# Optimization experiments

Hardware: AMD Instinct MI355X
Metric: run time of the kernel (lower is better)

Reference implementation:

```python
import math
import jax, jax.numpy as jnp
from jax import lax

D_MODEL = 1024
BATCH = 4
SEQ = 4096
DEPTH = 4
DEC_BATCH = 128
DEC_SEQ = 4
PAST_LEN = 2048
PAGE_SIZE = 128

N_MIXERS = 3
N_A = (DEPTH + 2) // 3
N_B = (DEPTH + 1) // 3
N_C = DEPTH // 3
DEEPNORM_ALPHA = (2 * DEPTH) ** 0.25
DEEPNORM_BETA = (8 * DEPTH) ** -0.25
LN_EPS = 1e-5
NORM_EPS = 1e-6
D_FF = 2816
PLE_DIM = 256
A_CHUNK = 128
A_INNER = 2 * D_MODEL
A_GROUPS = 16
A_GROUP_DIM = A_INNER // A_GROUPS
GDN_H = 8
GDN_DK = D_MODEL // GDN_H
GDN_DV = D_MODEL // GDN_H
GDN_WK = GDN_H * GDN_DK
GDN_WV = GDN_H * GDN_DV
GDN_QKV = 2 * GDN_WK + GDN_WV
GDN_PROJ = GDN_QKV + GDN_WV + 2 * GDN_H
GDN_CONV = 4
GDN_CHUNK = 64
NSA_H = 16
NSA_DH = D_MODEL // NSA_H
NSA_G = 4
NSA_HG = NSA_H // NSA_G
NSA_L_CMP = 32
NSA_L_SLC = 64
NSA_CMP_PER_SLC = NSA_L_SLC // NSA_L_CMP
NSA_N_SEL = 16
NSA_WINDOW = 512
NSA_WIN_QBLK = 128
NSA_SEL_ROWS = 128
NSA_CMP_HID = 256
NSA_Q = NSA_H * NSA_DH
NSA_KV = NSA_G * NSA_DH
NSA_PROJ = NSA_Q + 6 * NSA_KV + 3 * NSA_H
NSA_FORCE = 100.0
NEG_INF = -1e30
NUM_BUCKETS = 32
MAX_DISTANCE = 128


def layer_norm(x, g, b):
    xf = x.astype(jnp.float32)
    mu = xf.mean(-1, keepdims=True)
    var = jnp.square(xf - mu).mean(-1, keepdims=True)
    y = (xf - mu) * lax.rsqrt(var + LN_EPS) * g.astype(jnp.float32) + b.astype(jnp.float32)
    return y.astype(x.dtype)


def rms_norm(x, g):
    xf = x.astype(jnp.float32)
    return xf * lax.rsqrt(jnp.square(xf).mean(-1, keepdims=True) + NORM_EPS) * g.astype(jnp.float32)


def l2_normalize(x):
    xf = x.astype(jnp.float32)
    return (xf * lax.rsqrt(jnp.square(xf).sum(-1, keepdims=True) + NORM_EPS)).astype(x.dtype)


def post_norm(x, y, g, b):
    return layer_norm(DEEPNORM_ALPHA * x + y, g, b)


def swiglu(x, w_up, w_down):
    a, b = jnp.split(x @ w_up, 2, axis=-1)
    return (jax.nn.silu(a) * b) @ w_down


def masked_softmax(logits, mask, axis=-1):
    p = jax.nn.softmax(jnp.where(mask, logits, NEG_INF), axis=axis)
    return jnp.where(mask, p, 0.0)


def t5_bucket(dist):
    n = jnp.maximum(dist, 0)
    max_exact = NUM_BUCKETS // 2
    nf = jnp.maximum(n, 1).astype(jnp.float32)
    large = max_exact + (jnp.log(nf / max_exact) / math.log(MAX_DISTANCE / max_exact)
                         * (NUM_BUCKETS - max_exact)).astype(jnp.int32)
    large = jnp.minimum(large, NUM_BUCKETS - 1)
    return jnp.where(n < max_exact, n, large)


def t5_bias(tab, dist):
    return tab.astype(jnp.float32)[t5_bucket(dist)]


def chunk_mlp_mixer(x, w_in, ln_g, ln_b, w_s, b_s, w_out):
    B, T, _ = x.shape
    h = jax.nn.gelu(x @ w_in)
    u, v = h[..., :A_INNER], h[..., A_INNER:]
    v = layer_norm(v, ln_g, ln_b)
    n_chunks = -(-T // A_CHUNK)
    vb = jnp.pad(v, ((0, 0), (0, n_chunks * A_CHUNK - T), (0, 0)))
    vb = vb.reshape(B, n_chunks, A_CHUNK, A_GROUPS, A_GROUP_DIM)
    causal = jnp.tril(jnp.ones((A_CHUNK, A_CHUNK), bool))
    w_causal = jnp.where(causal, w_s, 0.0)
    s = jnp.einsum('gts,bnsgd->bntgd', w_causal, vb) + b_s.T[:, :, None]
    s = s.reshape(B, n_chunks * A_CHUNK, A_INNER)[:, :T]
    return (u * s) @ w_out, v


def gated_delta_chunked(q, k, v, g, beta, s0):
    B, T, H, _ = q.shape
    DV = v.shape[-1]
    C = min(GDN_CHUNK, T)
    n = -(-T // C)
    pad = n * C - T

    def blocks(a):
        a = jnp.pad(a, [(0, 0), (0, pad)] + [(0, 0)] * (a.ndim - 2))
        a = a.reshape((B, n, C) + a.shape[2:])
        return jnp.moveaxis(a, (1, 3), (0, 2)).astype(jnp.float32)

    qc, kc, vc, gc, bc = blocks(q), blocks(k), blocks(v), blocks(g), blocks(beta)
    gcum = jnp.cumsum(gc, axis=-1)
    incl = jnp.tril(jnp.ones((C, C), bool))
    strict = jnp.tril(jnp.ones((C, C), bool), -1)
    diff = gcum[..., :, None] - gcum[..., None, :]
    decay = jnp.where(incl, jnp.exp(jnp.where(incl, diff, 0.0)), 0.0)
    kbeta = kc * bc[..., None]
    a_mat = jnp.where(strict, jnp.einsum('nbhid,nbhjd->nbhij', kbeta, kc) * decay, 0.0)
    eye = jnp.eye(C, dtype=jnp.float32)
    t_inv = lax.linalg.triangular_solve(a_mat + eye, jnp.broadcast_to(eye, a_mat.shape),
                                        left_side=True, lower=True, unit_diagonal=True)
    u = t_inv @ (vc * bc[..., None])
    w = t_inv @ (kbeta * jnp.exp(gcum)[..., None])
    qk = jnp.where(incl, jnp.einsum('nbhid,nbhjd->nbhij', qc, kc) * decay, 0.0)

    def step(s, inp):
        q_i, k_i, u_i, w_i, g_i, qk_i = inp
        v_new = u_i - w_i @ s
        o_i = (q_i * jnp.exp(g_i)[..., None]) @ s + qk_i @ v_new
        g_last = g_i[..., -1:]
        s = s * jnp.exp(g_last)[..., None] + jnp.einsum(
            'bhcd,bhce->bhde', k_i * jnp.exp(g_last - g_i)[..., None], v_new)
        return s, o_i

    s_final, o = lax.scan(step, s0.astype(jnp.float32), (qc, kc, u, w, gcum, qk))
    o = jnp.moveaxis(o, (0, 2), (1, 3)).reshape(B, n * C, H, DV)[:, :T]
    return o, s_final.astype(s0.dtype)


def gated_deltanet_mixer(x, conv_buf, s0, w_in, conv_w, a_log, dt_bias, norm_g, w_out):
    B, T, _ = x.shape
    proj = x @ w_in
    qkv = proj[..., :GDN_QKV]
    z = proj[..., GDN_QKV:GDN_QKV + GDN_WV]
    b_logit = proj[..., GDN_QKV + GDN_WV:GDN_QKV + GDN_WV + GDN_H]
    a_logit = proj[..., GDN_QKV + GDN_WV + GDN_H:]
    xc = jnp.concatenate([conv_buf.astype(qkv.dtype), qkv], axis=1)
    conv = xc[:, 0:T] * conv_w[0]
    for j in range(1, GDN_CONV):
        conv = conv + xc[:, j:j + T] * conv_w[j]
    qkv = jax.nn.silu(conv)
    new_buf = xc[:, -(GDN_CONV - 1):]
    q = l2_normalize(qkv[..., :GDN_WK].reshape(B, T, GDN_H, GDN_DK)) * (GDN_DK ** -0.5)
    k = l2_normalize(qkv[..., GDN_WK:2 * GDN_WK].reshape(B, T, GDN_H, GDN_DK))
    v = qkv[..., 2 * GDN_WK:].reshape(B, T, GDN_H, GDN_DV)
    beta = jax.nn.sigmoid(b_logit)
    g = -jnp.exp(a_log) * jax.nn.softplus(a_logit + dt_bias)
    o, s_new = gated_delta_chunked(q, k, v, g, beta, s0)
    o = rms_norm(o, norm_g) * jax.nn.silu(z.reshape(B, T, GDN_H, GDN_DV)).astype(jnp.float32)
    return o.astype(x.dtype).reshape(B, T, GDN_WV) @ w_out, new_buf, s_new


def nsa_compress(rows, pe, w1, w2):
    B, Tk, G, dh = rows.shape
    n_cmp = Tk // NSA_L_CMP
    blk = rows[:, :n_cmp * NSA_L_CMP].reshape(B, n_cmp, NSA_L_CMP, G, dh) + pe[:, None, :]
    flat = jnp.swapaxes(blk, 2, 3).reshape(B, n_cmp, G, NSA_L_CMP * dh)
    return jax.nn.gelu(flat @ w1) @ w2


def nsa_compressed_attn(q, q_pos, k_cmp, v_cmp, tab):
    B, T, H, dh = q.shape
    n_cmp = k_cmp.shape[1]
    qg = q.reshape(B, T, NSA_G, NSA_HG, dh)
    s = jnp.einsum('btghd,bngd->bghtn', qg, k_cmp).astype(jnp.float32) * (dh ** -0.5)
    blk_end = jnp.arange(n_cmp) * NSA_L_CMP + NSA_L_CMP - 1
    dist = q_pos[:, None] - blk_end[None, :]
    bias = t5_bias(tab, dist).reshape(T, n_cmp, NSA_G, NSA_HG).transpose(2, 3, 0, 1)
    p = masked_softmax(s + bias, dist >= 0)
    o = jnp.einsum('bghtn,bngd->btghd', p.astype(v_cmp.dtype), v_cmp).reshape(B, T, H, dh)
    return o, p


def nsa_select_blocks(p_cmp, q_pos, n_keys):
    n_slc = -(-n_keys // NSA_L_SLC)
    ps = p_cmp.sum(axis=2)
    ps = jnp.pad(ps, ((0, 0), (0, 0), (0, 0), (0, n_slc * NSA_CMP_PER_SLC - ps.shape[-1])))
    ps = ps.reshape(ps.shape[:3] + (n_slc, NSA_CMP_PER_SLC)).sum(-1)
    j = jnp.arange(n_slc)[None, :]
    jq = (q_pos // NSA_L_SLC)[:, None]
    forced = (j == 0) | (j == jq) | (j == jq - 1)
    score = jnp.where(forced, NSA_FORCE, jnp.where(j > jq, -1.0, ps))
    _, idx = lax.top_k(score, min(NSA_N_SEL, n_slc))
    return idx


def nsa_selected_attn(q, q_pos, k_slc, v_slc, blk_idx, tab):
    B, T, H, dh = q.shape
    Tk = k_slc.shape[1]
    n_slc = -(-Tk // NSA_L_SLC)
    n_sel = blk_idx.shape[-1]

    def to_blocks(a):
        a = jnp.pad(a, ((0, 0), (0, n_slc * NSA_L_SLC - Tk), (0, 0), (0, 0)))
        return a.reshape(B, n_slc, NSA_L_SLC, NSA_G, dh).transpose(0, 3, 1, 2, 4)

    kb, vb = to_blocks(k_slc), to_blocks(v_slc)
    N = B * T
    n_steps = -(-N // NSA_SEL_ROWS)
# ... rest of the reference not shown
```

## Files before the change

### kernel.hip

```cpp
#include <hip/hip_runtime.h>
#include <cstdio>
#include <cstdint>
namespace pg8 {
#define PG8_LAS __attribute__((address_space(3)))
typedef unsigned short bf16_t;
typedef short bf16x8 __attribute__((ext_vector_type(8)));
typedef float f32x4 __attribute__((ext_vector_type(4)));
typedef unsigned u32x4 __attribute__((ext_vector_type(4)));
constexpr int BM = 256, BK = 64, HALF = 128, HTB = HALF * BK * 2  , STAGE_BYTES = 8 * HTB, NXCD = 8, WGM = 8;

__host__ __device__ __forceinline__ int lds_byte(int r, int c) { const int st = (r >> 4) * 2 + (c >> 5), rr = r & 15, cc = c & 31, ob = rr * 64 + cc * 2; return st * 1024 + (ob ^ (((ob >> 9) & 1) << 5)); }
__host__ __device__ __forceinline__ void stage_rc(int b, int& R, int& C) { const int st = b / 1024, sb = b % 1024, swz = sb ^ (((sb >> 9) & 1) << 5); R = (st >> 1) * 16 + swz / 64; C = (st & 1) * 32 + (swz % 64) / 2; }
__host__ __device__ __forceinline__ int perm32(int rho) { const int n = rho >> 4, i = rho & 15; return 8 * (i >> 2) + 4 * n + (i & 3); }

struct Unit { int pm, pn, ko; };
struct Gemm { const bf16_t* A; const bf16_t* Bt; int M, N, K, ld; };

struct StaticOrder {
    int nM, nN, nwg, G, c;
    __host__ __device__ void init(int M, int N, int G_, int c_) { nM = M / BM; nN = N / BM; nwg = nM * nN; G = G_; c = c_; }
    __host__ __device__ bool next(int i, Unit& u) const {
        const long L = (long)i * G + c; if (L >= nwg) return false;
        int wgid = (int)L; { const int q = nwg / NXCD, r = nwg % NXCD, xcd = wgid % NXCD, off = wgid / NXCD; wgid = (xcd < r ? xcd * (q + 1) : r * (q + 1) + (xcd - r) * q) + off; }
        const int nig = WGM * nN, gid = wgid / nig, fm = gid * WGM, gsz = (nM - fm) < WGM ? (nM - fm) : WGM;
// ... 359 lines not shown
        __builtin_amdgcn_s_waitcnt(0);
        unsigned nloc = b.st[0], nx = b.st[1];
        if (nloc == 0u) { xcd_barrier_complete(bar, b.x, nloc, nx); b.st[0] = nloc; b.st[1] = nx; }
        const unsigned old = xb_add(&bar[XB_XSUB(b.x)], 1u);
        const unsigned gen = old / nloc;
        if (old + 1u == (gen + 1u) * nloc) {
            __builtin_amdgcn_fence(__ATOMIC_RELEASE, "agent");
            asm volatile("s_waitcnt vmcnt(0)" ::: "memory");
            const unsigned og = xb_add(&bar[XB_TOP], 1u);
            const unsigned tg = og / nx;
            if (og + 1u == (tg + 1u) * nx) xb_add(&bar[XB_TOPGEN], 1u);
            else XB_SPIN(xb_ld(&bar[XB_TOPGEN]) == tg, bar);
            __builtin_amdgcn_fence(__ATOMIC_ACQUIRE, "agent");
            xb_add(&bar[XB_XGEN(b.x)], 1u);
            asm volatile("s_waitcnt vmcnt(0)" ::: "memory");
        } else {
            XB_SPIN(xb_ld(&bar[XB_XGEN(b.x)]) == gen, bar);
            __builtin_amdgcn_fence(__ATOMIC_ACQUIRE, "agent");
            asm volatile("s_waitcnt vmcnt(0)" ::: "memory");
        }
    }
    __syncthreads();
}
enum { I_XP = 0, I_XS, I_GS, I_GCONV, I_CKV, I_CWIN, I_PT, I_PP, I_PS, I_LNG, I_LNB, I_WUP, I_WDN, I_WG, I_WPJ, I_AWIN, I_ALNG, I_ALNB, I_AWS, I_ABS, I_AWOUT,
       I_BWIN, I_BCONV, I_BALOG, I_BDT, I_BNG, I_BWOUT, I_CWIN_W, I_CGB, I_CPE, I_CW1, I_CW2, I_CWOUT, I_T5, N_IN };
struct Ctx {
    LAS unsigned char* lds; unsigned char* ws; float* out; const float* const* in;
    int tid, lane, wave, G, gw, NGW;
};
#define WSF(off) ((float*)(c.ws + (off)))
#define WSB(off) ((bf16*)(c.ws + (off)))

__device__ __forceinline__ void tr_item(const float* W, int K, int N, bf16* WT, int mode, LAS float* scr, int item, int lane) {
    const int nblk = (N + 31) >> 5, kb = item / nblk, nb = item - kb * nblk, k0 = 64 * kb, n0 = 32 * nb;
    const int nn = n0 + (lane & 31); const bool ok = nn < N;
#pragma unroll 8
    for (int i = 0; i < 32; ++i) { const int kk = 2 * i + (lane >> 5); scr[kk * 33 + (lane & 31)] = ok ? W[(size_t)(k0 + kk) * N + nn] : 0.f; }
    LDS_WAIT(); asm volatile("" ::: "memory");
    const int cch = lane & 7;
#pragma unroll
    for (int j = 0; j < 4; ++j) { const int nl = (lane >> 3) + 8 * j, n = n0 + nl; const LAS float* s = scr + (8 * cch) * 33 + nl;
        if (n < N) { u32x4 o; o.x = pk2(s[0 * 33], s[1 * 33]); o.y = pk2(s[2 * 33], s[3 * 33]); o.z = pk2(s[4 * 33], s[5 * 33]); o.w = pk2(s[6 * 33], s[7 * 33]);
            int drow = n; if (mode == 1) { const int half = n >= DFF ? 1 : 0, idx = n - half * DFF; drow = (idx >> 7) * 256 + half * 128 + (idx & 127); }
            *(u32x4*)(WT + (size_t)drow * K + k0 + 8 * cch) = o; } }
    LDS_WAIT(); asm volatile("" ::: "memory");
}
__device__ __forceinline__ void prologue_phase(const Ctx& c) {
    LAS float* scr = (LAS float*)(c.lds + c.wave * 16384);
    constexpr int IT_UP = 16 * 176, IT_DN = 44 * 32, IT_G = 16 * 32, IT_P = 4 * 32, IT_AIN = 16 * 128, IT_AOUT = 32 * 32, IT_BIN = 16 * 129, IT_CIN = 16 * 82, IT_C1 = 32 * 8;
    constexpr int NIT = 8 * IT_UP + 8 * IT_DN + 4 * IT_G + 4 * IT_P + 2 * IT_AIN + 2 * IT_AOUT + IT_BIN + IT_G + IT_CIN + IT_G + 2 * IT_C1;
    for (int it = c.gw; it < NIT; it += c.NGW) {
        int r = it, mi;
        if (r < 8 * IT_UP) { mi = r / IT_UP; tr_item(c.in[I_WUP] + (size_t)mi * 1024 * 5632, 1024, 5632, WSB(WS_WUP + mi * SZ_WUP), 1, scr, r - mi * IT_UP, c.lane); continue; } r -= 8 * IT_UP;
        if (r < 8 * IT_DN) { mi = r / IT_DN; tr_item(c.in[I_WDN] + (size_t)mi * 2816 * 1024, 2816, 1024, WSB(WS_WDN + mi * SZ_WDN), 0, scr, r - mi * IT_DN, c.lane); continue; } r -= 8 * IT_DN;
        if (r < 4 * IT_G) { mi = r / IT_G; tr_item(c.in[I_WG] + (size_t)mi * 1024 * 1024, 1024, 1024, WSB(WS_WG + mi * SZ_WG), 0, scr, r - mi * IT_G, c.lane); continue; } r -= 4 * IT_G;
        if (r < 4 * IT_P) { mi = r / IT_P; tr_item(c.in[I_WPJ] + (size_t)mi * 256 * 1024, 256, 1024, WSB(WS_WP + mi * SZ_WP), 0, scr, r - mi * IT_P, c.lane); continue; } r -= 4 * IT_P;
        if (r < 2 * IT_AIN) { mi = r / IT_AIN; tr_item(c.in[I_AWIN] + (size_t)mi * 1024 * 4096, 1024, 4096, WSB(WS_WAIN + mi * SZ_WAIN), 0, scr, r - mi * IT_AIN, c.lane); continue; } r -= 2 * IT_AIN;
        if (r < 2 * IT_AOUT) { mi = r / IT_AOUT; tr_item(c.in[I_AWOUT] + (size_t)mi * 2048 * 1024, 2048, 1024, WSB(WS_WAOUT + mi * SZ_WAOUT), 0, scr, r - mi * IT_AOUT, c.lane); continue; } r -= 2 * IT_AOUT;
        if (r < IT_BIN) { tr_item(c.in[I_BWIN], 1024, NBIN_REAL, WSB(WS_WBIN), 0, scr, r, c.lane); continue; } r -= IT_BIN;
        if (r < IT_G) { tr_item(c.in[I_BWOUT], 1024, 1024, WSB(WS_WBOUT), 0, scr, r, c.lane); continue; } r -= IT_G;
        if (r < IT_CIN) { tr_item(c.in[I_CWIN_W], 1024, NCIN_REAL, WSB(WS_WCIN), 0, scr, r, c.lane); continue; } r -= IT_CIN;
        if (r < IT_G) { tr_item(c.in[I_CWOUT], 1024, 1024, WSB(WS_WCOUT), 0, scr, r, c.lane); continue; } r -= IT_G;
        mi = r / IT_C1; tr_item(c.in[I_CW1] + (size_t)mi * 2048 * 256, 2048, 256, WSB(WS_WC1 + mi * SZ_WC1), 0, scr, r - mi * IT_C1, c.lane);
    }
    for (int i4 = c.gw * 64 + c.lane; i4 < 2 * 16 * 128 * 128 / 4; i4 += c.NGW * 64) { const int t = (i4 >> 5) & 127, s0 = (i4 & 31) * 4; const f32x4 w = *((const f32x4*)c.in[I_AWS] + i4);
        u32x2 o; o.x = pk2(s0 <= t ? w.x : 0.f, s0 + 1 <= t ? w.y : 0.f); o.y = pk2(s0 + 2 <= t ? w.z : 0.f, s0 + 3 <= t ? w.w : 0.f); *((u32x2*)WSB(WS_WSM) + i4) = o; }
    for (int r = c.gw; r < (NBIN - NBIN_REAL) + (NCIN - NCIN_REAL); r += c.NGW) {
        bf16* row = r < (NBIN - NBIN_REAL) ? WSB(WS_WBIN) + (size_t)(NBIN_REAL + r) * 1024 : WSB(WS_WCIN) + (size_t)(NCIN_REAL + r - (NBIN - NBIN_REAL)) * 1024;
        const u32x4 z = {0u, 0u, 0u, 0u}; *(u32x4*)(row + c.lane * 8) = z; *(u32x4*)(row + 512 + c.lane * 8) = z; }
    for (int row = c.gw; row < M; row += c.NGW) {
        const float* src = row < MP ? c.in[I_XP] + (size_t)row * 1024 : c.in[I_XS] + (size_t)(row - MP) * 1024;
        float* xd = WSF(WS_X) + (size_t)row * 1024; bf16* xn = WSB(WS_XNB) + (size_t)row * 1024;
#pragma unroll
        for (int j = 0; j < 4; ++j) { const f32x4 v = *((const f32x4*)src + c.lane + 64 * j); *((f32x4*)xd + c.lane + 64 * j) = v; u32x2 w; w.x = pk2(v.x, v.y); w.y = pk2(v.z, v.w); *((u32x2*)xn + c.lane + 64 * j) = w; }
    }
    for (int r = c.gw; r < 4 * M; r += c.NGW) {
        const int l = r / M, row = r - l * M;
        const float* src = row < MP ? c.in[I_PP] + ((size_t)l * MP + row) * 256 : c.in[I_PS] + ((size_t)l * MS + (row - MP)) * 256;
        const f32x4 v = *((const f32x4*)src + c.lane); u32x2 w; w.x = pk2(v.x, v.y); w.y = pk2(v.z, v.w); *((u32x2*)(WSB(WS_PBF) + (size_t)r * 256) + c.lane) = w;
    }
}
__device__ __forceinline__ void ln_phase(const Ctx& c, const float* g, const float* b, const int nsplit, const float sc) {
// ... 123 lines not shown
#pragma unroll
              for (int i = 0; i < 8; ++i) { const int tk = tk0 + i;
#pragma unroll
                  for (int part = 0; part < 3; ++part) { float a0 = 0.f, a1 = 0.f;
#pragma unroll
                      for (int j = 0; j < 4; ++j) { a0 += xr[part][i + j].x * wv[part][j].x; a1 += xr[part][i + j].y * wv[part][j].y; }
                      a0 = siluf(a0); a1 = siluf(a1);
                      if (part < 2) { const float ss = wave_sum(a0 * a0 + a1 * a1); const float sc = (1.f / sqrtf(ss + NORM_EPS)) * (part == 0 ? 0.08838834764831845f : 1.f); a0 *= sc; a1 *= sc; }
                      if (part == 0) { *(LAS unsigned*)(qb + tk * 136 + 2 * c.lane) = pk2(a0, a1); const float eg = expf(gc[tk]); *(unsigned*)(GQG + (size_t)unit * 8192 + tk * 128 + 2 * c.lane) = pk2(a0 * eg, a1 * eg); }
                      else if (part == 1) { *(LAS unsigned*)(kb + tk * 136 + 2 * c.lane) = pk2(a0, a1); kf[tk * 129 + 2 * c.lane] = a0; kf[tk * 129 + 2 * c.lane + 1] = a1; }
                      else { vf[tk * 129 + 2 * c.lane] = a0; vf[tk * 129 + 2 * c.lane + 1] = a1; } } } }
            __syncthreads();
            { const int fr = c.lane & 15, rq = c.lane >> 4;
#pragma unroll 1
              for (int bi = c.wave; bi < 16; bi += 8) {
                  const int mbj = bi < 10 ? (bi == 0 ? 0 : bi == 1 ? 0 : bi == 2 ? 1 : bi == 3 ? 0 : bi == 4 ? 1 : bi == 5 ? 2 : bi == 6 ? 0 : bi == 7 ? 1 : bi == 8 ? 2 : 3) : (bi == 10 ? 1 : bi == 11 ? 2 : bi == 12 ? 3 : bi == 13 ? 2 : bi == 14 ? 3 : 3);
                  const int nbi = bi < 10 ? (bi == 0 ? 0 : bi <= 2 ? 1 : bi <= 5 ? 2 : 3) : (bi <= 12 ? 0 : bi <= 14 ? 1 : 2);
                  const int i = 16 * nbi + fr, j0 = 16 * mbj + 4 * rq;
                  f32x4 akk = {0.f, 0.f, 0.f, 0.f}, aqk = {0.f, 0.f, 0.f, 0.f};
                  if (bi < 10) {
#pragma unroll
                      for (int ks = 0; ks < 4; ++ks) { const bf16x8_t xk = *(const LAS bf16x8_t*)(kb + (16 * mbj + fr) * 136 + 32 * ks + 8 * rq), yk = *(const LAS bf16x8_t*)(kb + i * 136 + 32 * ks + 8 * rq), yq = *(const LAS bf16x8_t*)(qb + i * 136 + 32 * ks + 8 * rq);
                          akk = MFMA16(xk, yk, akk); aqk = MFMA16(xk, yq, aqk); } }
                  const float gi = gc[i], bi_ = bt[i]; f32x4 av, qv;
#pragma unroll
                  for (int r = 0; r < 4; ++r) { const int j = j0 + r; const float dec = (i >= j) ? expf(gi - gc[j]) : 0.f; av[r] = (i > j) ? bi_ * akk[r] * dec : 0.f; qv[r] = (i >= j) ? aqk[r] * dec : 0.f; }
                  *(LAS f32x4*)(Am + i * 64 + j0) = av; u32x2 wv; wv.x = pk2(qv[0], qv[1]); wv.y = pk2(qv[2], qv[3]); *(u32x2*)(GQK + ((size_t)unit * 64 + i) * 64 + j0) = wv; } }
            __syncthreads();
            if (c.tid < 256) { const bool isw = c.tid >= 128; const int cc = c.tid & 127; float x[64];
#pragma unroll
                for (int i = 0; i < 64; ++i) x[i] = 0.f;
#pragma unroll
                for (int i = 0; i < 64; ++i) { float r = isw ? kf[i * 129 + cc] * bt[i] * expf(gc[i]) : vf[i * 129 + cc] * bt[i];
#pragma unroll
                    for (int j4 = 0; j4 < (i + 3) / 4; ++j4) { const f32x4 a4 = *(const LAS f32x4*)(Am + i * 64 + 4 * j4); r -= (a4.x * x[4 * j4] + a4.y * x[4 * j4 + 1]) + (a4.z * x[4 * j4 + 2] + a4.w * x[4 * j4 + 3]); }
                    x[i] = r; if (isw) GW[((size_t)unit * 64 + i) * 128 + cc] = (bf16)f2bf(r); }
                if (!isw) { float* dst = GUT + ((size_t)unit * 128 + cc) * 64;
#pragma unroll
                    for (int k = 0; k < 16; ++k) *(f32x4*)(dst + 4 * k) = (f32x4){x[4 * k], x[4 * k + 1], x[4 * k + 2], x[4 * k + 3]}; } }
            for (int idx = c.tid; idx < 1024; idx += 512) { const int dk = idx & 127, ch = idx >> 7; const float gl = gc[63]; unsigned e[4];
#pragma unroll
                for (int k = 0; k < 4; ++k) { const int c0 = 8 * ch + 2 * k; e[k] = pk2(kf[c0 * 129 + dk] * expf(gl - gc[c0]), kf[(c0 + 1) * 129 + dk] * expf(gl - gc[c0 + 1])); }
                *(u32x4*)(GKDT + (size_t)unit * 8192 + dk * 64 + 8 * ch) = (u32x4){e[0], e[1], e[2], e[3]}; }
            if (c.tid == 0) GEG[unit] = expf(gc[63]);
        } else {
            const int su = unit - 2048, h = su & 7, b = su >> 3;
            LAS float* q4 = lb; LAS float* k4 = q4 + 512; LAS float* v4 = k4 + 512; LAS float* red = v4 + 512; LAS float* o4 = red + 512; LAS float* g4 = o4 + 512; LAS float* b4 = g4 + 4;
            const float* cst = c.in[I_GCONV] + (size_t)b * 3 * 3072;
            { const int t = c.tid >> 7, chl = c.tid & 127;
#pragma unroll
              for (int part = 0; part < 3; ++part) { const int ch = part * 1024 + h * 128 + chl; float a = 0.f;
#pragma unroll
                  for (int j = 0; j < 4; ++j) { const int mm = t + j; const float x = mm < 3 ? cst[mm * 3072 + ch] : PJ[(size_t)(MP + 4 * b + mm - 3) * NBIN + ch]; a += x * cw[j * 3072 + ch]; }
                  (part == 0 ? q4 : (part == 1 ? k4 : v4))[t * 128 + chl] = siluf(a); }
              if (c.tid < 4) { const size_t row = MP + 4 * b + c.tid; const float bl = PJ[row * NBIN + 4096 + h], al = PJ[row * NBIN + 4104 + h];
                  const float x = al + dtb[h]; const float sp = x > 20.f ? x : log1pf(expf(x)); g4[c.tid] = -expf(alog[h]) * sp; b4[c.tid] = sigmoid_f(bl); } }
            __syncthreads();
            { const int t = c.tid >> 7, chl = c.tid & 127; float sq = 0.f, sk = 0.f;
              for (int d = 0; d < 128; ++d) { const float a = q4[t * 128 + d], bb = k4[t * 128 + d]; sq += a * a; sk += bb * bb; }
              const float qv = q4[t * 128 + chl] * (1.f / sqrtf(sq + NORM_EPS)) * 0.08838834764831845f, kv = k4[t * 128 + chl] * (1.f / sqrtf(sk + NORM_EPS));
              __syncthreads();
              q4[t * 128 + chl] = qv; k4[t * 128 + chl] = kv; }
            __syncthreads();
            const int dv = c.tid & 127, part = c.tid >> 7;
            float S[32];
            const float* S0 = c.in[I_GS] + (((size_t)b * 8 + h) * 128 + part * 32) * 128 + dv;
#pragma unroll
            for (int i = 0; i < 32; ++i) S[i] = S0[(size_t)i * 128];
// ... 258 lines not shown
}
constexpr int AT_ROWB = 144;
constexpr int AT_KB = 0, AT_VB = 2 * 64 * AT_ROWB, AT_PS = 4 * 64 * AT_ROWB, AT_SEL = AT_PS + 4 * 64 * 64 * 4, AT_BIAS = AT_SEL + 512, AT_END = AT_BIAS + 16 * 128 * 4;
static_assert(AT_END <= MISC_OFF, "attention LDS map");
struct AtRegs { u32x4 k, v; };
__device__ __forceinline__ AtRegs at_load(const bf16* kbase, const bf16* vbase, int vpitch, int tid) {
    AtRegs r; r.k = *(const u32x4*)(kbase + tid * 8); r.v = *(const u32x4*)(vbase + (size_t)(tid >> 3) * vpitch + (tid & 7) * 8); return r; }
__device__ __forceinline__ void at_store(LAS unsigned char* L, int buf, const AtRegs& r, int tid) {
    *(LAS u32x4*)(L + AT_KB + buf * 64 * AT_ROWB + (tid >> 3) * AT_ROWB + (tid & 7) * 16) = r.k; *(LAS u32x4*)(L + AT_VB + buf * 64 * AT_ROWB + (tid >> 3) * AT_ROWB + (tid & 7) * 16) = r.v; }
__device__ __forceinline__ void at_qk(LAS unsigned char* L, int buf, const bf16x8_t (&qf)[2][2], f32x4 (&st)[4][2], int fr, int rq) {
#pragma unroll
    for (int mb = 0; mb < 4; ++mb) { st[mb][0] = (f32x4){0.f, 0.f, 0.f, 0.f}; st[mb][1] = (f32x4){0.f, 0.f, 0.f, 0.f}; }
#pragma unroll
    for (int s = 0; s < 2; ++s)
#pragma unroll
        for (int mb = 0; mb < 4; ++mb) { const bf16x8_t kf = *(const LAS bf16x8_t*)(L + AT_KB + buf * 64 * AT_ROWB + (16 * mb + fr) * AT_ROWB + (32 * s + 8 * rq) * 2);
            st[mb][0] = MFMA16(kf, qf[0][s], st[mb][0]); st[mb][1] = MFMA16(kf, qf[1][s], st[mb][1]); }
}
__device__ __forceinline__ void at_pv(LAS unsigned char* L, int buf, const f32x4 (&st)[4][2], f32x4 (&ot)[4][2], int fr, int rq) {
#pragma unroll
    for (int s = 0; s < 2; ++s) { bf16x8_t pf[2];
#pragma unroll
        for (int nb = 0; nb < 2; ++nb) { u32x4 w; w.x = pk2(st[2 * s][nb].x, st[2 * s][nb].y); w.y = pk2(st[2 * s][nb].z, st[2 * s][nb].w); w.z = pk2(st[2 * s + 1][nb].x, st[2 * s + 1][nb].y); w.w = pk2(st[2 * s + 1][nb].z, st[2 * s + 1][nb].w);
            pf[nb] = __builtin_bit_cast(bf16x8_t, w); }
#pragma unroll
        for (int mb = 0; mb < 4; ++mb) { const LAS unsigned char* vp = L + AT_VB + buf * 64 * AT_ROWB + (16 * mb + fr) * AT_ROWB + (32 * s + 4 * rq) * 2;
            u32x4 w; const u32x2 lo = *(const LAS u32x2*)vp, hi = *(const LAS u32x2*)(vp + 32); w.x = lo.x; w.y = lo.y; w.z = hi.x; w.w = hi.y; const bf16x8_t vf = __builtin_bit_cast(bf16x8_t, w);
            ot[mb][0] = MFMA16(vf, pf[0], ot[mb][0]); ot[mb][1] = MFMA16(vf, pf[1], ot[mb][1]); } }
}
template <int MODE> __device__ __forceinline__ void at_softmax(f32x4 (&st)[4][2], f32x4 (&ot)[4][2], float (&m)[2], float (&l)[2], const bool (&rowok)[2], float cb, const LAS float* bias_h, int dist0  , int wlim) {
#pragma unroll
    for (int nb = 0; nb < 2; ++nb) { float mx = -1e30f;
#pragma unroll
        for (int mb = 0; mb < 4; ++mb)
#pragma unroll
            for (int i = 0; i < 4; ++i) { float s;
                if (MODE == 0) s = rowok[nb] ? st[mb][nb][i] + cb : -1e30f;
                else { const int dist = dist0 + 16 * nb - 16 * mb - i; const bool ok = rowok[nb] && dist >= 0 && dist < wlim; const int dd = dist < 0 ? 0 : (dist > 127 ? 127 : dist); const float bv = bias_h[dd]; s = ok ? st[mb][nb][i] + bv : -1e30f; }
                st[mb][nb][i] = s; mx = fmaxf(mx, s); }
        mx = fmaxf(mx, __shfl_xor(mx, 16)); mx = fmaxf(mx, __shfl_xor(mx, 32));
        const float mn = fmaxf(m[nb], mx), sc = __expf(m[nb] - mn); float ls = 0.f;
#pragma unroll
        for (int mb = 0; mb < 4; ++mb)
#pragma unroll
            for (int i = 0; i < 4; ++i) { const float s = st[mb][nb][i]; const float pe = __expf(s - mn); const float p = s > -1e29f ? pe : 0.f; st[mb][nb][i] = p; ls += p; }
        l[nb] = l[nb] * sc + ls; m[nb] = mn;
#pragma unroll
        for (int mb = 0; mb < 4; ++mb) ot[mb][nb] *= sc; }
}
template <bool ADD> __device__ __forceinline__ void at_finish(f32x4 (&ot)[4][2], float (&l)[2], const float (&gate)[2], LAS f32x4* park, int lane) {
#pragma unroll
    for (int nb = 0; nb < 2; ++nb) { float Ls = l[nb]; Ls += __shfl_xor(Ls, 16); Ls += __shfl_xor(Ls, 32); const float inv = Ls > 0.f ? gate[nb] / Ls : 0.f;
#pragma unroll
        for (int mb = 0; mb < 4; ++mb) { f32x4 v = ot[mb][nb] * inv; if (ADD) v += park[(mb * 2 + nb) * 64 + lane]; ot[mb][nb] = v; } }
}
__device__ __forceinline__ void at_park(const f32x4 (&ot)[4][2], LAS f32x4* park, int lane) {
#pragma unroll
    for (int nb = 0; nb < 2; ++nb)
#pragma unroll
        for (int mb = 0; mb < 4; ++mb) park[(mb * 2 + nb) * 64 + lane] = ot[mb][nb];
}
__device__ __forceinline__ void nsa_attn_prompt_phase(const Ctx& c) {
    const float* PJ = WSF(WC_PROJ); const float* gb = c.in[I_CGB]; bf16* OA = WSB(WC_OA);
    const bf16* KSB = WSB(WC_KSB); const bf16* VST = WSB(WC_VST); const bf16* KWB = WSB(WC_KWB); const bf16* VWT = WSB(WC_VWT); const bf16* KCB = WSB(WC_KCB); const bf16* VCT = WSB(WC_VCT);
    __syncthreads();
    { LAS float* bt = (LAS float*)(c.lds + AT_BIAS);
      for (int i = c.tid; i < 16 * 128; i += 512) { const int h = i >> 7, d = i & 127; bt[i] = c.in[I_T5][(int)T5_LUT[d] * 16 + h]; } }
    __syncthreads();
    for (int u = blockIdx.x; u < 1024; u += c.G) {
        LAS unsigned char* L = c.lds; asm volatile("" : "+v"(L));
        int tid = c.tid; asm volatile("" : "+v"(tid));
        const int lane = tid & 63, fr = lane & 15, rq = lane >> 4, w = c.wave, hg = w >> 1, tq0 = (w & 1) * 32;
        const int bg = (u & 255) >> 4, r16 = u & 15, k4 = u >> 8, qb = k4 == 0 ? r16 : (k4 == 1 ? 31 - r16 : (k4 == 2 ? 32 + r16 : 63 - r16)), b = bg >> 2, g = bg & 3, h = g * 4 + hg;
        const LAS float* bias_h = (const LAS float*)(L + AT_BIAS) + h * 128; const float cb = bias_h[127];
        LAS float* PS = (LAS float*)(L + AT_PS); LAS unsigned long long* SEL = (LAS unsigned long long*)(L + AT_SEL);
        bf16x8_t qf[2][2]; float gate_c[2], gate_s[2], gate_w[2]; size_t row[2];
#pragma unroll
        for (int nb = 0; nb < 2; ++nb) { row[nb] = (size_t)b * SEQ + 64 * qb + tq0 + 16 * nb + fr; const float* qr = PJ + row[nb] * NCIN;
#pragma unroll
            for (int s = 0; s < 2; ++s) { const f32x4 a = *(const f32x4*)(qr + h * 64 + 32 * s + 8 * rq) * 0.125f, bq = *(const f32x4*)(qr + h * 64 + 32 * s + 8 * rq + 4) * 0.125f;
                u32x4 wv; wv.x = pk2(a.x, a.y); wv.y = pk2(a.z, a.w); wv.z = pk2(bq.x, bq.y); wv.w = pk2(bq.z, bq.w); qf[nb][s] = __builtin_bit_cast(bf16x8_t, wv); }
            gate_c[nb] = sigmoid_f(qr[2560 + h] + gb[h]); gate_s[nb] = sigmoid_f(qr[2576 + h] + gb[16 + h]); gate_w[nb] = sigmoid_f(qr[2592 + h] + gb[32 + h]); }
        f32x4 ot[4][2], st[4][2]; float m[2], l[2]; bool rowok[2] = {true, true};
        LAS f32x4* park = (LAS f32x4*)(L + AT_PS) + w * 512;
#pragma unroll
        for (int mb = 0; mb < 4; ++mb) { ot[mb][0] = (f32x4){0.f, 0.f, 0.f, 0.f}; ot[mb][1] = (f32x4){0.f, 0.f, 0.f, 0.f}; }
        const int tl0 = 64 * qb + tq0 + fr;
        { __syncthreads();
          const AtRegs r0 = at_load(KCB + (size_t)bg * 128 * 64, VCT + (size_t)bg * 64 * 128, 128, tid), r1 = at_load(KCB + ((size_t)bg * 128 + 64) * 64, VCT + (size_t)bg * 64 * 128 + 64, 128, tid);
          at_store(L, 0, r0, tid); at_store(L, 1, r1, tid);
          __syncthreads();
          float cm[2] = {-1e30f, -1e30f}, cl[2] = {0.f, 0.f};
#pragma unroll
          for (int cc = 0; cc < 2; ++cc) { at_qk(L, cc, qf, st, fr, rq);
#pragma unroll
              for (int nb = 0; nb < 2; ++nb) { float mx = -1e30f; const int t = tl0 + 16 * nb;
#pragma unroll
                  for (int mb = 0; mb < 4; ++mb)
#pragma unroll
                      for (int i = 0; i < 4; ++i) { const int n = 64 * cc + 16 * mb + 4 * rq + i, dist = t - (32 * n + 31);
                          const float bv = bias_h[dist < 0 ? 0 : (dist > 127 ? 127 : dist)]; const float sv = dist >= 0 ? st[mb][nb][i] + bv : -1e30f; st[mb][nb][i] = sv; mx = fmaxf(mx, sv); }
                  mx = fmaxf(mx, __shfl_xor(mx, 16)); mx = fmaxf(mx, __shfl_xor(mx, 32));
                  const float mn = fmaxf(cm[nb], mx); float ls = 0.f;
#pragma unroll
                  for (int mb = 0; mb < 4; ++mb)
#pragma unroll
                      for (int i = 0; i < 4; ++i) { const float pe = __expf(st[mb][nb][i] - mn); ls += st[mb][nb][i] > -1e29f ? pe : 0.f; }
                  cl[nb] = cl[nb] * __expf(cm[nb] - mn) + ls; cm[nb] = mn; } }
          float cinv[2];
#pragma unroll
          for (int nb = 0; nb < 2; ++nb) { float ls = cl[nb]; ls += __shfl_xor(ls, 16); ls += __shfl_xor(ls, 32); cinv[nb] = ls > 0.f ? 1.f / ls : 0.f; l[nb] = ls > 0.f ? 0.25f : 0.f; }
#pragma unroll
          for (int cc = 0; cc < 2; ++cc) { at_qk(L, cc, qf, st, fr, rq);
#pragma unroll
              for (int nb = 0; nb < 2; ++nb) { const int t = tl0 + 16 * nb; LAS float* psr = PS + ((hg * 64 + tq0 + 16 * nb + fr) * 64 + 2 * rq) + 32 * cc;
#pragma unroll
                  for (int mb = 0; mb < 4; ++mb) {
#pragma unroll
                      for (int i = 0; i < 4; ++i) { const int n = 64 * cc + 16 * mb + 4 * rq + i, dist = t - (32 * n + 31);
                          const float bv = bias_h[dist < 0 ? 0 : (dist > 127 ? 127 : dist)]; const float pe = __expf(fminf(st[mb][nb][i] + bv - cm[nb], 0.f)) * cinv[nb]; st[mb][nb][i] = dist >= 0 ? pe : 0.f; }
                      *(LAS f32x2*)(psr + 8 * mb) = (f32x2){st[mb][nb][0] + st[mb][nb][1], st[mb][nb][2] + st[mb][nb][3]}; } }
              at_pv(L, cc, st, ot, fr, rq); }
          at_finish<false>(ot, l, gate_c, park, lane);
        }
        __syncthreads();
        { for (int i8 = 0; i8 < 8; ++i8) { const int tq = 8 * w + i8; unsigned long long sel;
              if (qb <= 15) sel = (2ull << qb) - 1ull;
              else { const float ps = (PS[(0 * 64 + tq) * 64 + lane] + PS[(1 * 64 + tq) * 64 + lane]) + (PS[(2 * 64 + tq) * 64 + lane] + PS[(3 * 64 + tq) * 64 + lane]);
                  const bool forced = (lane == 0) || (lane == qb) || (lane == qb - 1); const float sc = forced ? 100.f : (lane > qb ? -1.f : ps); int cnt = 0;
#pragma unroll 4
                  for (int k = 0; k < 64; ++k) { const float sk = readlane_f(sc, k); cnt += (sk > sc || (sk == sc && k < lane)) ? 1 : 0; }
                  sel = __ballot(cnt < 16) & ((2ull << qb) - 1ull); }
              if (lane == 0) SEL[tq] = sel; } }
        __syncthreads();
        unsigned long long selm[2], uni;
        { selm[0] = SEL[tq0 + fr]; selm[1] = SEL[tq0 + 16 + fr]; unsigned long long a = SEL[lane];
#pragma unroll
          for (int o = 1; o < 64; o <<= 1) a |= __shfl_xor(a, o);
          uni = a; }
        at_park(ot, park, lane);
#pragma unroll
        for (int mb = 0; mb < 4; ++mb) { ot[mb][0] = (f32x4){0.f, 0.f, 0.f, 0.f}; ot[mb][1] = (f32x4){0.f, 0.f, 0.f, 0.f}; }
        m[0] = m[1] = -1e30f; l[0] = l[1] = 0.f;
        { unsigned long long todo = __builtin_amdgcn_readfirstlane((unsigned)uni) | ((unsigned long long)__builtin_amdgcn_readfirstlane((unsigned)(uni >> 32)) << 32);
          int j = __builtin_ctzll(todo), buf = 0;
          AtRegs rg = at_load(KSB + ((size_t)bg * SEQ + 64 * j) * 64, VST + (size_t)bg * 64 * SEQ + 64 * j, SEQ, tid);
          for (;;) { at_store(L, buf, rg, tid); todo &= todo - 1ull; const bool more = todo != 0ull; const int jn = more ? __builtin_ctzll(todo) : 0;
              __syncthreads();
              if (more) rg = at_load(KSB + ((size_t)bg * SEQ + 64 * jn) * 64, VST + (size_t)bg * 64 * SEQ + 64 * jn, SEQ, tid);
              at_qk(L, buf, qf, st, fr, rq);
              rowok[0] = (selm[0] >> j) & 1ull; rowok[1] = (selm[1] >> j) & 1ull;
              if (j + 3 <= qb) at_softmax<0>(st, ot, m, l, rowok, cb, bias_h, 0, 0); else at_softmax<1>(st, ot, m, l, rowok, cb, bias_h, tl0 - (64 * j + 4 * rq), 1 << 30);
              at_pv(L, buf, st, ot, fr, rq);
              if (!more) break; j = jn; buf ^= 1; }
          at_finish<true>(ot, l, gate_s, park, lane); at_park(ot, park, lane); }
        __syncthreads();
#pragma unroll
        for (int mb = 0; mb < 4; ++mb) { ot[mb][0] = (f32x4){0.f, 0.f, 0.f, 0.f}; ot[mb][1] = (f32x4){0.f, 0.f, 0.f, 0.f}; }
        m[0] = m[1] = -1e30f; l[0] = l[1] = 0.f; rowok[0] = rowok[1] = true;
        { int j = qb >= 8 ? qb - 8 : 0, buf = 0;
          AtRegs rg = at_load(KWB + ((size_t)bg * SEQ + 64 * j) * 64, VWT + (size_t)bg * 64 * SEQ + 64 * j, SEQ, tid);
          for (;;) { at_store(L, buf, rg, tid); const bool more = j < qb; const int jn = j + 1;
              __syncthreads();
              if (more) rg = at_load(KWB + ((size_t)bg * SEQ + 64 * jn) * 64, VWT + (size_t)bg * 64 * SEQ + 64 * jn, SEQ, tid);
              at_qk(L, buf, qf, st, fr, rq);
              if (j + 3 <= qb && j + 8 > qb) at_softmax<0>(st, ot, m, l, rowok, cb, bias_h, 0, 0); else at_softmax<1>(st, ot, m, l, rowok, cb, bias_h, tl0 - (64 * j + 4 * rq), 512);
              at_pv(L, buf, st, ot, fr, rq);
              if (!more) break; j = jn; buf ^= 1; }
          at_finish<true>(ot, l, gate_w, park, lane); }
#pragma unroll
        for (int nb = 0; nb < 2; ++nb)
#pragma unroll
            for (int mb = 0; mb < 4; ++mb) { u32x2 wv; wv.x = pk2(ot[mb][nb].x, ot[mb][nb].y); wv.y = pk2(ot[mb][nb].z, ot[mb][nb].w); *(u32x2*)(OA + row[nb] * 1024 + h * 64 + 16 * mb + 4 * rq) = wv; }
    }
}
constexpr int PH_PER_SUB = 9, N_PHASES = 2 + 12 * PH_PER_SUB;
struct Args { const float* in[N_IN]; float* out; unsigned char* ws; int ph_lo, ph_hi, bli, pad; };
__host__ __device__ inline bool phase_exists(int ph) {
    if (ph < 2) return true; const int r = ph - 2, sub3 = r / PH_PER_SUB, slot = r % PH_PER_SUB, L = sub3 / 3, s = sub3 % 3, kind = (L == 1) ? 1 : (L == 2 ? 2 : 0);
    if (slot == 0 || slot == 5 || slot == 6) return true;
    if (slot == 7) return s == 2;
    if (slot == 8) return false;
    if (s != 1) return false;
    if (kind == 0) return slot <= 2; if (kind == 1) return slot <= 3; return true;
}

#ifndef PROBE
#define PROBE 0
#endif
#define TW(cls, ...) do { __VA_ARGS__; if (PROBE == (cls)) { __VA_ARGS__; } } while (0)
#define IN(k) (lo <= (k) && (k) < hi)
#define SEAM(k) do { if (IN(k) && (k) + 1 < hi) xcd_barrier(bar); } while (0)
template <int L, int S> __device__ __forceinline__ void run_sub(const Ctx& c, const XcdBarrier& bar, const int lo, const int hi) {
    constexpr int kind = (L == 1) ? 1 : (L == 2 ? 2 : 0), ia = (L == 3) ? 1 : 0, base = 2 + (3 * L + S) * PH_PER_SUB;
    LAS unsigned char* ring = c.lds;
    if (IN(base)) {
        if constexpr (S != 1) { constexpr int j = S >> 1; pg8::Gemm g{S == 0 ? WSB(WS_XNB) : WSB(WS_XN), WSB(WS_WUP + (size_t)(2 * L + j) * SZ_WUP), M, 5632, 1024}; pg8::StaticOrder So; So.init(M, 5632, c.G, (int)blockIdx.x);
            pg8::EpiGate E{WSB(WS_H), DFF}; TW(1, pg8::gemm_phase<pg8::EpiGate, pg8::StaticOrder, true, true>(ring, g, So, E)); }
        else if constexpr (kind == 0) { pg8::Gemm g{WSB(WS_XN), WSB(WS_WAIN + (size_t)ia * SZ_WAIN), M, 4096, 1024}; pg8::StaticOrder So; So.init(M, 4096, c.G, (int)blockIdx.x);
// ... 83 lines not shown
```

Measured before the change: 7.121 ms.

## Vectorize weight transpose, use exp2 softmax, split triangular-solve accumulators

The prologue weight transpose now reads 64x64 tiles with float4 loads instead of 64x32 scalar loads, and the LDS scratch stride becomes 65. Attention softmax folds log2(e) into the query scale and the T5 bias table so it can call the hardware exp2 directly. It also adds a mode for window blocks that skips masking, and computes row max and exp on vectors. The delta-rule triangular solve uses four partial accumulators to shorten the dependency chain. This adds more registers per lane in the transpose and changes floating-point summation order.

```diff
diff --git a/kernel.hip b/kernel.hip
--- a/kernel.hip
+++ b/kernel.hip
@@ -415,22 +415,24 @@
 #define WSB(off) ((bf16*)(c.ws + (off)))
 
 __device__ __forceinline__ void tr_item(const float* W, int K, int N, bf16* WT, int mode, LAS float* scr, int item, int lane) {
-    const int nblk = (N + 31) >> 5, kb = item / nblk, nb = item - kb * nblk, k0 = 64 * kb, n0 = 32 * nb;
-    const int nn = n0 + (lane & 31); const bool ok = nn < N;
-#pragma unroll 8
-    for (int i = 0; i < 32; ++i) { const int kk = 2 * i + (lane >> 5); scr[kk * 33 + (lane & 31)] = ok ? W[(size_t)(k0 + kk) * N + nn] : 0.f; }
+    const int nblk = (N + 63) >> 6, kb = item / nblk, nb = item - kb * nblk, k0 = 64 * kb, n0 = 64 * nb;
+    const int r = lane >> 4, c4 = lane & 15; const bool ok = n0 + 4 * c4 < N;
+    f32x4 v[16];
+#pragma unroll
+    for (int i = 0; i < 16; ++i) v[i] = ok ? *(const f32x4*)(W + (size_t)(k0 + 4 * i + r) * N + n0 + 4 * c4) : (f32x4){0.f, 0.f, 0.f, 0.f};
+#pragma unroll
+    for (int i = 0; i < 16; ++i) { LAS float* d = scr + (4 * i + r) * 65 + 4 * c4; d[0] = v[i].x; d[1] = v[i].y; d[2] = v[i].z; d[3] = v[i].w; }
     LDS_WAIT(); asm volatile("" ::: "memory");
-    const int cch = lane & 7;
-#pragma unroll
-    for (int j = 0; j < 4; ++j) { const int nl = (lane >> 3) + 8 * j, n = n0 + nl; const LAS float* s = scr + (8 * cch) * 33 + nl;
-        if (n < N) { u32x4 o; o.x = pk2(s[0 * 33], s[1 * 33]); o.y = pk2(s[2 * 33], s[3 * 33]); o.z = pk2(s[4 * 33], s[5 * 33]); o.w = pk2(s[6 * 33], s[7 * 33]);
+#pragma unroll
+    for (int j = 0; j < 8; ++j) { const int id = lane + 64 * j, nl = id >> 3, cch = id & 7, n = n0 + nl; const LAS float* s = scr + (8 * cch) * 65 + nl;
+        if (n < N) { u32x4 o; o.x = pk2(s[0 * 65], s[1 * 65]); o.y = pk2(s[2 * 65], s[3 * 65]); o.z = pk2(s[4 * 65], s[5 * 65]); o.w = pk2(s[6 * 65], s[7 * 65]);
             int drow = n; if (mode == 1) { const int half = n >= DFF ? 1 : 0, idx = n - half * DFF; drow = (idx >> 7) * 256 + half * 128 + (idx & 127); }
             *(u32x4*)(WT + (size_t)drow * K + k0 + 8 * cch) = o; } }
     LDS_WAIT(); asm volatile("" ::: "memory");
 }
 __device__ __forceinline__ void prologue_phase(const Ctx& c) {
-    LAS float* scr = (LAS float*)(c.lds + c.wave * 16384);
-    constexpr int IT_UP = 16 * 176, IT_DN = 44 * 32, IT_G = 16 * 32, IT_P = 4 * 32, IT_AIN = 16 * 128, IT_AOUT = 32 * 32, IT_BIN = 16 * 129, IT_CIN = 16 * 82, IT_C1 = 32 * 8;
+    LAS float* scr = (LAS float*)(c.lds + c.wave * 16640);
+    constexpr int IT_UP = 16 * 88, IT_DN = 44 * 16, IT_G = 16 * 16, IT_P = 4 * 16, IT_AIN = 16 * 64, IT_AOUT = 32 * 16, IT_BIN = 16 * 65, IT_CIN = 16 * 41, IT_C1 = 32 * 4;
     constexpr int NIT = 8 * IT_UP + 8 * IT_DN + 4 * IT_G + 4 * IT_P + 2 * IT_AIN + 2 * IT_AOUT + IT_BIN + IT_G + IT_CIN + IT_G + 2 * IT_C1;
     for (int it = c.gw; it < NIT; it += c.NGW) {
         int r = it, mi;
@@ -620,8 +622,10 @@
                 for (int i = 0; i < 64; ++i) x[i] = 0.f;
 #pragma unroll
                 for (int i = 0; i < 64; ++i) { float r = isw ? kf[i * 129 + cc] * bt[i] * expf(gc[i]) : vf[i * 129 + cc] * bt[i];
-#pragma unroll
-                    for (int j4 = 0; j4 < (i + 3) / 4; ++j4) { const f32x4 a4 = *(const LAS f32x4*)(Am + i * 64 + 4 * j4); r -= (a4.x * x[4 * j4] + a4.y * x[4 * j4 + 1]) + (a4.z * x[4 * j4 + 2] + a4.w * x[4 * j4 + 3]); }
+                    float pa[4] = {0.f, 0.f, 0.f, 0.f};
+#pragma unroll
+                    for (int j4 = 0; j4 < (i + 3) / 4; ++j4) { const f32x4 a4 = *(const LAS f32x4*)(Am + i * 64 + 4 * j4); pa[j4 & 3] += (a4.x * x[4 * j4] + a4.y * x[4 * j4 + 1]) + (a4.z * x[4 * j4 + 2] + a4.w * x[4 * j4 + 3]); }
+                    r -= (pa[0] + pa[1]) + (pa[2] + pa[3]);
                     x[i] = r; if (isw) GW[((size_t)unit * 64 + i) * 128 + cc] = (bf16)f2bf(r); }
                 if (!isw) { float* dst = GUT + ((size_t)unit * 128 + cc) * 64;
 #pragma unroll
@@ -946,18 +950,20 @@
 #pragma unroll
     for (int nb = 0; nb < 2; ++nb) { float mx = -1e30f;
 #pragma unroll
-        for (int mb = 0; mb < 4; ++mb)
-#pragma unroll
-            for (int i = 0; i < 4; ++i) { float s;
-                if (MODE == 0) s = rowok[nb] ? st[mb][nb][i] + cb : -1e30f;
-                else { const int dist = dist0 + 16 * nb - 16 * mb - i; const bool ok = rowok[nb] && dist >= 0 && dist < wlim; const int dd = dist < 0 ? 0 : (dist > 127 ? 127 : dist); const float bv = bias_h[dd]; s = ok ? st[mb][nb][i] + bv : -1e30f; }
-                st[mb][nb][i] = s; mx = fmaxf(mx, s); }
+        for (int mb = 0; mb < 4; ++mb) {
+            if (MODE == 2) st[mb][nb] = st[mb][nb] + cb;
+            else if (MODE == 0) { const f32x4 t = st[mb][nb] + cb; st[mb][nb] = rowok[nb] ? t : (f32x4){-1e30f, -1e30f, -1e30f, -1e30f}; }
+            else {
+#pragma unroll
+                for (int i = 0; i < 4; ++i) { const int dist = dist0 + 16 * nb - 16 * mb - i; const bool ok = rowok[nb] && dist >= 0 && dist < wlim; const int dd = dist < 0 ? 0 : (dist > 127 ? 127 : dist); const float bv = bias_h[dd]; st[mb][nb][i] = ok ? st[mb][nb][i] + bv : -1e30f; } }
+            mx = fmaxf(fmaxf(mx, fmaxf(st[mb][nb][0], st[mb][nb][1])), fmaxf(st[mb][nb][2], st[mb][nb][3])); }
         mx = fmaxf(mx, __shfl_xor(mx, 16)); mx = fmaxf(mx, __shfl_xor(mx, 32));
-        const float mn = fmaxf(m[nb], mx), sc = __expf(m[nb] - mn); float ls = 0.f;
-#pragma unroll
-        for (int mb = 0; mb < 4; ++mb)
-#pragma unroll
-            for (int i = 0; i < 4; ++i) { const float s = st[mb][nb][i]; const float pe = __expf(s - mn); const float p = s > -1e29f ? pe : 0.f; st[mb][nb][i] = p; ls += p; }
+        const float mn = fmaxf(m[nb], mx), sc = __builtin_amdgcn_exp2f(m[nb] - mn); float ls = 0.f;
+#pragma unroll
+        for (int mb = 0; mb < 4; ++mb) { const f32x4 d = st[mb][nb] - mn; f32x4 p;
+#pragma unroll
+            for (int i = 0; i < 4; ++i) { const float pe = __builtin_amdgcn_exp2f(d[i]); p[i] = (MODE == 1) ? (st[mb][nb][i] > -1e29f ? pe : 0.f) : pe; }
+            st[mb][nb] = p; ls += (p[0] + p[1]) + (p[2] + p[3]); }
         l[nb] = l[nb] * sc + ls; m[nb] = mn;
 #pragma unroll
         for (int mb = 0; mb < 4; ++mb) ot[mb][nb] *= sc; }
@@ -979,7 +985,7 @@
     const bf16* KSB = WSB(WC_KSB); const bf16* VST = WSB(WC_VST); const bf16* KWB = WSB(WC_KWB); const bf16* VWT = WSB(WC_VWT); const bf16* KCB = WSB(WC_KCB); const bf16* VCT = WSB(WC_VCT);
     __syncthreads();
     { LAS float* bt = (LAS float*)(c.lds + AT_BIAS);
-      for (int i = c.tid; i < 16 * 128; i += 512) { const int h = i >> 7, d = i & 127; bt[i] = c.in[I_T5][(int)T5_LUT[d] * 16 + h]; } }
+      for (int i = c.tid; i < 16 * 128; i += 512) { const int h = i >> 7, d = i & 127; bt[i] = c.in[I_T5][(int)T5_LUT[d] * 16 + h] * 1.4426950408889634f; } }
     __syncthreads();
     for (int u = blockIdx.x; u < 1024; u += c.G) {
         LAS unsigned char* L = c.lds; asm volatile("" : "+v"(L));
@@ -992,7 +998,7 @@
 #pragma unroll
         for (int nb = 0; nb < 2; ++nb) { row[nb] = (size_t)b * SEQ + 64 * qb + tq0 + 16 * nb + fr; const float* qr = PJ + row[nb] * NCIN;
 #pragma unroll
-            for (int s = 0; s < 2; ++s) { const f32x4 a = *(const f32x4*)(qr + h * 64 + 32 * s + 8 * rq) * 0.125f, bq = *(const f32x4*)(qr + h * 64 + 32 * s + 8 * rq + 4) * 0.125f;
+            for (int s = 0; s < 2; ++s) { const f32x4 a = *(const f32x4*)(qr + h * 64 + 32 * s + 8 * rq) * 0.18033688011112042f, bq = *(const f32x4*)(qr + h * 64 + 32 * s + 8 * rq + 4) * 0.18033688011112042f;
                 u32x4 wv; wv.x = pk2(a.x, a.y); wv.y = pk2(a.z, a.w); wv.z = pk2(bq.x, bq.y); wv.w = pk2(bq.z, bq.w); qf[nb][s] = __builtin_bit_cast(bf16x8_t, wv); }
             gate_c[nb] = sigmoid_f(qr[2560 + h] + gb[h]); gate_s[nb] = sigmoid_f(qr[2576 + h] + gb[16 + h]); gate_w[nb] = sigmoid_f(qr[2592 + h] + gb[32 + h]); }
         f32x4 ot[4][2], st[4][2]; float m[2], l[2]; bool rowok[2] = {true, true};
@@ -1019,8 +1025,8 @@
 #pragma unroll
                   for (int mb = 0; mb < 4; ++mb)
 #pragma unroll
-                      for (int i = 0; i < 4; ++i) { const float pe = __expf(st[mb][nb][i] - mn); ls += st[mb][nb][i] > -1e29f ? pe : 0.f; }
-                  cl[nb] = cl[nb] * __expf(cm[nb] - mn) + ls; cm[nb] = mn; } }
+                      for (int i = 0; i < 4; ++i) { const float pe = __builtin_amdgcn_exp2f(st[mb][nb][i] - mn); ls += st[mb][nb][i] > -1e29f ? pe : 0.f; }
+                  cl[nb] = cl[nb] * __builtin_amdgcn_exp2f(cm[nb] - mn) + ls; cm[nb] = mn; } }
           float cinv[2];
 #pragma unroll
           for (int nb = 0; nb < 2; ++nb) { float ls = cl[nb]; ls += __shfl_xor(ls, 16); ls += __shfl_xor(ls, 32); cinv[nb] = ls > 0.f ? 1.f / ls : 0.f; l[nb] = ls > 0.f ? 0.25f : 0.f; }
@@ -1032,7 +1038,7 @@
                   for (int mb = 0; mb < 4; ++mb) {
 #pragma unroll
                       for (int i = 0; i < 4; ++i) { const int n = 64 * cc + 16 * mb + 4 * rq + i, dist = t - (32 * n + 31);
-                          const float bv = bias_h[dist < 0 ? 0 : (dist > 127 ? 127 : dist)]; const float pe = __expf(fminf(st[mb][nb][i] + bv - cm[nb], 0.f)) * cinv[nb]; st[mb][nb][i] = dist >= 0 ? pe : 0.f; }
+                          const float bv = bias_h[dist < 0 ? 0 : (dist > 127 ? 127 : dist)]; const float pe = __builtin_amdgcn_exp2f(fminf(st[mb][nb][i] + bv - cm[nb], 0.f)) * cinv[nb]; st[mb][nb][i] = dist >= 0 ? pe : 0.f; }
                       *(LAS f32x2*)(psr + 8 * mb) = (f32x2){st[mb][nb][0] + st[mb][nb][1], st[mb][nb][2] + st[mb][nb][3]}; } }
               at_pv(L, cc, st, ot, fr, rq); }
           at_finish<false>(ot, l, gate_c, park, lane);
@@ -1078,7 +1084,7 @@
               __syncthreads();
               if (more) rg = at_load(KWB + ((size_t)bg * SEQ + 64 * jn) * 64, VWT + (size_t)bg * 64 * SEQ + 64 * jn, SEQ, tid);
               at_qk(L, buf, qf, st, fr, rq);
-              if (j + 3 <= qb && j + 8 > qb) at_softmax<0>(st, ot, m, l, rowok, cb, bias_h, 0, 0); else at_softmax<1>(st, ot, m, l, rowok, cb, bias_h, tl0 - (64 * j + 4 * rq), 512);
+              if (j + 3 <= qb && j + 8 > qb) at_softmax<2>(st, ot, m, l, rowok, cb, bias_h, 0, 0); else at_softmax<1>(st, ot, m, l, rowok, cb, bias_h, tl0 - (64 * j + 4 * rq), 512);
               at_pv(L, buf, st, ot, fr, rq);
               if (!more) break; j = jn; buf ^= 1; }
           at_finish<true>(ot, l, gate_w, park, lane); }
```

Measured after the change: 6.930 ms. 2.7% less time.
